# Optimization experiments

Hardware: AMD Instinct MI355X
Metric: run time of the kernel (lower is better)

Reference implementation:

```python
"""Hybrid streaming-encoder trunk layer (Hymba-style parallel head groups).

Each layer splits its mixing width (= D_MODEL) into two head groups that read the
same residual-stream input x (the post-normalised stream):
  group A: differential attention, 4 heads, block-causal chunk mask (CHUNK=64), rotary q/k
  group B: gMLP spatial gating, 4 channel groups, causal lower-triangular 128x128
           position mixing inside 128-position chunks
One combined input projection feeds both groups. The group outputs are concatenated
and passed through one output projection. DeepNorm post-LayerNorm follows, then a gated
MLP with a causal depthwise width-3 convolution on the gate branch, then DeepNorm
post-LayerNorm again.

Inputs: x (BATCH, SEQ, D_MODEL) float32 plus per-layer parameters stacked on a
leading DEPTH axis. Output: (BATCH, SEQ, D_MODEL).
"""
import math
import jax, jax.numpy as jnp
from jax import lax

D_MODEL = 1024
BATCH = 4
SEQ = 8192
DEPTH = 1

CHUNK = 64
Q_BLOCK = 128
ATT_WIDTH = D_MODEL // 2
N_DIFF_HEADS = 4
DIFF_HEAD_DIM = ATT_WIDTH // (2 * N_DIFF_HEADS)
GMLP_WIDTH = D_MODEL - ATT_WIDTH
N_GMLP_GROUPS = 4
GMLP_GROUP_DIM = GMLP_WIDTH // N_GMLP_GROUPS
GMLP_CHUNK = 128
IN_WIDTH = 3 * ATT_WIDTH + 2 * GMLP_WIDTH
D_FF = 2816
CONV_WIDTH = 3
ROPE_THETA = 10000.0
LN_EPS = 1e-5
DEEPNORM_ALPHA = (2 * DEPTH) ** 0.25
DEEPNORM_BETA = (8 * DEPTH) ** -0.25


def layer_norm(x, g, b):
    xf = x.astype(jnp.float32)
    mu = jnp.mean(xf, axis=-1, keepdims=True)
    var = jnp.mean(jnp.square(xf - mu), axis=-1, keepdims=True)
    y = (xf - mu) * lax.rsqrt(var + LN_EPS) * g.astype(jnp.float32) + b.astype(jnp.float32)
    return y.astype(x.dtype)


def rms_norm(x, g):
    xf = x.astype(jnp.float32)
    y = xf * lax.rsqrt(jnp.mean(jnp.square(xf), axis=-1, keepdims=True) + LN_EPS) * g.astype(jnp.float32)
    return y.astype(x.dtype)


def rope_tables(seq_len):
    pos = jnp.arange(seq_len, dtype=jnp.float32)
    inv_freq = 1.0 / (ROPE_THETA ** (jnp.arange(0, DIFF_HEAD_DIM, 2, dtype=jnp.float32) / DIFF_HEAD_DIM))
    ang = pos[:, None] * inv_freq[None, :]
    ang = jnp.concatenate([ang, ang], axis=-1)
    return jnp.cos(ang), jnp.sin(ang)


def apply_rope(t, cos, sin):
    half = DIFF_HEAD_DIM // 2
    t1, t2 = t[..., :half], t[..., half:]
    rot = jnp.concatenate([-t2, t1], axis=-1)
    out = t.astype(jnp.float32) * cos[None, :, None, :] + rot.astype(jnp.float32) * sin[None, :, None, :]
    return out.astype(t.dtype)


def diff_attention(q, k, v, lam, cos, sin):
    """q, k: (B, S, 2H, dh); v: (B, S, H, 2dh) -> (B, S, H, 2dh). Block-causal chunk mask."""
    B, S = q.shape[0], q.shape[1]
    n_blk = S // Q_BLOCK
    q = apply_rope(q, cos, sin) * (DIFF_HEAD_DIM ** -0.5)
    k = apply_rope(k, cos, sin)
    q_blocks = q.reshape(B, n_blk, Q_BLOCK, 2 * N_DIFF_HEADS, DIFF_HEAD_DIM).transpose(1, 0, 3, 2, 4)
    kt = k.transpose(0, 2, 1, 3)
    vt = v.transpose(0, 2, 1, 3)
    k_chunk = jnp.arange(S, dtype=jnp.int32) // CHUNK
    q_chunk = k_chunk.reshape(n_blk, Q_BLOCK)

    def one_block(args):
        q_blk, qc = args
        s = jnp.einsum('bhqd,bhkd->bhqk', q_blk, kt, preferred_element_type=jnp.float32)
        mask = k_chunk[None, :] <= qc[:, None]
        p = jax.nn.softmax(jnp.where(mask, s, -jnp.inf), axis=-1)
        p = p.reshape(B, N_DIFF_HEADS, 2, Q_BLOCK, S)
        a = (p[:, :, 0] - lam * p[:, :, 1]).astype(vt.dtype)
        return jnp.einsum('bhqk,bhkd->bhqd', a, vt)

    o = lax.map(one_block, (q_blocks, q_chunk))
    return o.transpose(1, 0, 3, 2, 4).reshape(B, S, N_DIFF_HEADS, 2 * DIFF_HEAD_DIM)


def spatial_gating(z, ln_g, ln_b, w_s, b_s):
    """gMLP spatial gating. z: (B, S, 2*GMLP_WIDTH) after GELU -> (B, S, GMLP_WIDTH)."""
    B, S = z.shape[0], z.shape[1]
    n_c = S // GMLP_CHUNK
    u, vg = z[..., :GMLP_WIDTH], z[..., GMLP_WIDTH:]
    vg = vg.reshape(B, S, N_GMLP_GROUPS, GMLP_GROUP_DIM)
    vg = layer_norm(vg, ln_g.reshape(N_GMLP_GROUPS, GMLP_GROUP_DIM), ln_b.reshape(N_GMLP_GROUPS, GMLP_GROUP_DIM))
    vg = vg.reshape(B, n_c, GMLP_CHUNK, N_GMLP_GROUPS, GMLP_GROUP_DIM)
    w_causal = jnp.tril(w_s)
    gate = jnp.einsum('gts,bcsgd->bctgd', w_causal, vg) + b_s.T[None, None, :, :, None]
    u = u.reshape(B, n_c, GMLP_CHUNK, N_GMLP_GROUPS, GMLP_GROUP_DIM)
    return (u * gate).reshape(B, S, GMLP_WIDTH)


def causal_dwconv(h, w, b):
    S = h.shape[1]
    hp = jnp.pad(h, ((0, 0), (CONV_WIDTH - 1, 0), (0, 0)))
    y = b
    for j in range(CONV_WIDTH):
        y = y + w[j] * hp[:, j:j + S]
    return y


def setup_inputs(seed: int = 0) -> dict:
    key = jax.random.key(seed)
    ks = jax.random.split(key, 24)
    f32 = jnp.float32
    nrm = lambda k, shape, scale: jax.random.normal(k, shape, f32) * scale
    L = DEPTH
    return {
        "x": jax.random.normal(ks[0], (BATCH, SEQ, D_MODEL), f32),
        "w_in": nrm(ks[1], (L, D_MODEL, IN_WIDTH), D_MODEL ** -0.5),
        "lambda_q1": nrm(ks[2], (L, DIFF_HEAD_DIM), 0.1),
        "lambda_k1": nrm(ks[3], (L, DIFF_HEAD_DIM), 0.1),
        "lambda_q2": nrm(ks[4], (L, DIFF_HEAD_DIM), 0.1),
        "lambda_k2": nrm(ks[5], (L, DIFF_HEAD_DIM), 0.1),
        "subln_g": 1.0 + nrm(ks[6], (L, 2 * DIFF_HEAD_DIM), 0.02),
        "gmlp_ln_g": 1.0 + nrm(ks[7], (L, GMLP_WIDTH), 0.02),
        "gmlp_ln_b": nrm(ks[8], (L, GMLP_WIDTH), 0.02),
        "w_spatial": nrm(ks[9], (L, N_GMLP_GROUPS, GMLP_CHUNK, GMLP_CHUNK), GMLP_CHUNK ** -0.5),
        "b_spatial": 1.0 + nrm(ks[10], (L, N_GMLP_GROUPS, GMLP_CHUNK), 0.02),
        "w_out": nrm(ks[11], (L, D_MODEL, D_MODEL), D_MODEL ** -0.5 * DEEPNORM_BETA),
        "ln1_g": 1.0 + nrm(ks[12], (L, D_MODEL), 0.02),
        "ln1_b": nrm(ks[13], (L, D_MODEL), 0.02),
        "w_gate": nrm(ks[14], (L, D_MODEL, D_FF), D_MODEL ** -0.5),
        "w_up": nrm(ks[15], (L, D_MODEL, D_FF), D_MODEL ** -0.5),
        "conv_w": nrm(ks[16], (L, CONV_WIDTH, D_FF), CONV_WIDTH ** -0.5),
        "conv_b": nrm(ks[17], (L, D_FF), 0.02),
        "w_down": nrm(ks[18], (L, D_FF, D_MODEL), D_FF ** -0.5 * DEEPNORM_BETA),
        "ln2_g": 1.0 + nrm(ks[19], (L, D_MODEL), 0.02),
        "ln2_b": nrm(ks[20], (L, D_MODEL), 0.02),
    }


def reference(x, w_in, lambda_q1, lambda_k1, lambda_q2, lambda_k2, subln_g, gmlp_ln_g, gmlp_ln_b,
              w_spatial, b_spatial, w_out, ln1_g, ln1_b, w_gate, w_up, conv_w, conv_b, w_down,
              ln2_g, ln2_b):
    B, S, _ = x.shape
    cos, sin = rope_tables(S)
    for l in range(DEPTH):
        lambda_init = 0.8 - 0.6 * math.exp(-0.3 * l)
        h = jnp.einsum('bsd,de->bse', x, w_in[l])
        qa = h[..., :ATT_WIDTH].reshape(B, S, 2 * N_DIFF_HEADS, DIFF_HEAD_DIM)
        ka = h[..., ATT_WIDTH:2 * ATT_WIDTH].reshape(B, S, 2 * N_DIFF_HEADS, DIFF_HEAD_DIM)
        va = h[..., 2 * ATT_WIDTH:3 * ATT_WIDTH].reshape(B, S, N_DIFF_HEADS, 2 * DIFF_HEAD_DIM)
        zb = h[..., 3 * ATT_WIDTH:]

        lam = (jnp.exp(jnp.sum(lambda_q1[l].astype(jnp.float32) * lambda_k1[l].astype(jnp.float32)))
               - jnp.exp(jnp.sum(lambda_q2[l].astype(jnp.float32) * lambda_k2[l].astype(jnp.float32)))
               + lambda_init)
        oa = diff_attention(qa, ka, va, lam, cos, sin)
        oa = (rms_norm(oa, subln_g[l]) * (1.0 - lambda_init)).reshape(B, S, ATT_WIDTH)

        ob = spatial_gating(jax.nn.gelu(zb, approximate=False), gmlp_ln_g[l], gmlp_ln_b[l],
                            w_spatial[l], b_spatial[l])

        mix = jnp.einsum('bse,ed->bsd', jnp.concatenate([oa, ob], axis=-1), w_out[l])
        x = layer_norm(DEEPNORM_ALPHA * x + mix, ln1_g[l], ln1_b[l])

        g = jnp.einsum('bsd,df->bsf', x, w_gate[l])
        up = jnp.einsum('bsd,df->bsf', x, w_up[l])
        g = causal_dwconv(g, conv_w[l], conv_b[l])
        f = jnp.einsum('bsf,fd->bsd', jax.nn.silu(g) * up, w_down[l])
        x = layer_norm(DEEPNORM_ALPHA * x + f, ln2_g[l], ln2_b[l])
    return x
```

## Files before the change

kernel.hip:

```cpp
#include <hip/hip_runtime.h>
#include <hip/hip_cooperative_groups.h>
#include <cstdio>
#include <cstdint>
namespace cg = cooperative_groups;
namespace pg8 {
#define PG8_LAS __attribute__((address_space(3)))
typedef unsigned short bf16_t;
typedef short bf16x8 __attribute__((ext_vector_type(8)));
typedef float f32x4 __attribute__((ext_vector_type(4)));
typedef unsigned u32x4 __attribute__((ext_vector_type(4)));
constexpr int BM = 256, BK = 64, HALF = 128, HTB = HALF * BK * 2  , STAGE_BYTES = 8 * HTB, NXCD = 8, WGM = 8;

__host__ __device__ __forceinline__ int lds_byte(int r, int c) { const int st = (r >> 4) * 2 + (c >> 5), rr = r & 15, cc = c & 31, ob = rr * 64 + cc * 2; return st * 1024 + (ob ^ (((ob >> 9) & 1) << 5)); }
__host__ __device__ __forceinline__ void stage_rc(int b, int& R, int& C) { const int st = b / 1024, sb = b % 1024, swz = sb ^ (((sb >> 9) & 1) << 5); R = (st >> 1) * 16 + swz / 64; C = (st & 1) * 32 + (swz % 64) / 2; }
__host__ __device__ __forceinline__ int perm32(int rho) { const int n = rho >> 4, i = rho & 15; return 8 * (i >> 2) + 4 * n + (i & 3); }

struct Unit { int pm, pn; };
struct Gemm { const bf16_t* A; const bf16_t* Bt; int M, N, K; };

struct StaticOrder {
    int nM, nN, nwg, G, c;
    __host__ __device__ void init(int M, int N, int G_, int c_) { nM = M / BM; nN = N / BM; nwg = nM * nN; G = G_; c = c_; }
    __host__ __device__ bool next(int i, Unit& u) const {
        const long L = (long)i * G + c; if (L >= nwg) return false;
        int wgid = (int)L; { const int q = nwg / NXCD, r = nwg % NXCD, xcd = wgid % NXCD, off = wgid / NXCD; wgid = (xcd < r ? xcd * (q + 1) : r * (q + 1) + (xcd - r) * q) + off; }
        const int nig = WGM * nN, gid = wgid / nig, fm = gid * WGM, gsz = (nM - fm) < WGM ? (nM - fm) : WGM;
        u.pm = fm + ((wgid % nig) % gsz); u.pn = (wgid % nig) / gsz; return true;
    }
    __device__ __forceinline__ void a_ready(const Unit&) const {}
    __device__ __forceinline__ void done(const Unit&) const {}
};

__device__ __forceinline__ unsigned cvt_pk_bf16(float lo, float hi) { unsigned r; asm volatile("v_cvt_pk_bf16_f32 %0, %1, %2" : "=v"(r) : "v"(lo), "v"(hi)); return r; }
typedef float f32x2 __attribute__((ext_vector_type(2)));
__device__ __forceinline__ f32x2 gelu_pk(f32x2 v) {
    const f32x2 av = __builtin_elementwise_abs(v), d = av * 0.2316418882f + 1.0f;
    f32x2 t; t.x = __builtin_amdgcn_rcpf(d.x); t.y = __builtin_amdgcn_rcpf(d.y);
    f32x2 q = t * 0.5307027145f + (-0.7265760135f); q = q * t + 0.7107068705f; q = q * t + (-0.142248368f); q = q * t + 0.127414796f; q = q * t;
    const f32x2 s = (v * v) * (-0.72134752044f);
    f32x2 e; e.x = __builtin_amdgcn_exp2f(s.x); e.y = __builtin_amdgcn_exp2f(s.y);
    const f32x2 m = v * (q * e), r = v - m;
    f32x2 o; o.x = v.x < 0.f ? m.x : r.x; o.y = v.y < 0.f ? m.y : r.y; return o;
}
template <class Epi, class Sched, bool ALIGN_EPI = false, bool SP2 = false>
__device__ __forceinline__ void gemm_phase(PG8_LAS unsigned char* lds, const Gemm g, const Sched& S, const Epi& E) {
    const int tid = threadIdx.x, wid = __builtin_amdgcn_readfirstlane(tid >> 6), lane = tid & 63, wr = wid >> 2, wc = wid & 3, fr = lane & 15, fq = lane >> 4;
    const int K = g.K, nt = K / BK;
    unsigned voffA[2], voffB[2];
#pragma unroll
    for (int i = 0; i < 2; ++i) { int R, C; stage_rc(tid * 16 + i * 8192, R, C); const int Rb = Epi::PERM ? ((R & ~31) + perm32(R & 31)) : R;
        voffA[i] = (unsigned)(R * K + C) * 2u; voffB[i] = (unsigned)(Rb * K + C) * 2u; }
    const size_t kstep = (size_t)(BK * 2);
    const size_t hstep = (size_t)HALF * K * 2;
    const size_t tstep = 2 * hstep;
    const unsigned ldsw = (unsigned)wid * 1024u;
    const int aoff = lds_byte(wr * 64 + fr, fq * 8), boff = lds_byte(wc * 32 + fr, fq * 8);
#define PG8_SA(b, h) (((b) * 2 + (h)) * HTB)
#define PG8_SB(b, h) ((4 + (b) * 2 + (h)) * HTB)
#define PG8_STAGE(bufoff, gbase, voff) do { _Pragma("unroll") for (int _i = 0; _i < 2; ++_i) \
        __builtin_amdgcn_global_load_lds((const unsigned*)((const char*)(gbase) + (voff)[_i]), (PG8_LAS unsigned*)(lds + (bufoff) + ldsw + _i * 8192), 16, 0, 0); } while (0)
#define PG8_LDA(dst, b, h) do { _Pragma("unroll") for (int m = 0; m < 4; ++m) _Pragma("unroll") for (int k = 0; k < 2; ++k) dst[m][k] = *(const PG8_LAS bf16x8*)(lds + PG8_SA(b, h) + aoff + m * 2048 + k * 1024); } while (0)
#define PG8_LDB(dst, b, h) do { _Pragma("unroll") for (int n = 0; n < 2; ++n) _Pragma("unroll") for (int k = 0; k < 2; ++k) dst[n][k] = *(const PG8_LAS bf16x8*)(lds + PG8_SB(b, h) + boff + n * 2048 + k * 1024); } while (0)
#define PG8_MMA(ai, bj, At, Bt) do { __builtin_amdgcn_s_setprio(1); _Pragma("unroll") for (int m = 0; m < 4; ++m) _Pragma("unroll") for (int n = 0; n < 2; ++n) _Pragma("unroll") for (int k = 0; k < 2; ++k) \
        acc[ai][bj][m][n] = __builtin_amdgcn_mfma_f32_16x16x32_bf16(Bt[n][k], At[m][k], acc[ai][bj][m][n], 0, 0, 0); __builtin_amdgcn_s_setprio(0); } while (0)
#define PG8_WAIT_V(n) asm volatile("s_waitcnt vmcnt(" #n ")" ::: "memory")
#define PG8_WAIT_L(n) asm volatile("s_waitcnt lgkmcnt(" #n ")" ::: "memory")
#define PG8_BAR __builtin_amdgcn_s_barrier()
#define PG8_SCHED __builtin_amdgcn_sched_barrier(0)
    Unit cur, nxt; int ui = 0;
    if (!S.next(0, cur)) return;
    f32x4 acc[2][2][4][2];
#pragma unroll
    for (int a = 0; a < 2; ++a)
#pragma unroll
        for (int b = 0; b < 2; ++b)
#pragma unroll
            for (int m = 0; m < 4; ++m)
#pragma unroll
                for (int n = 0; n < 2; ++n) acc[a][b][m][n] = (f32x4){0.f, 0.f, 0.f, 0.f};
    bf16x8 At[4][2], B0[2][2], B1[2][2];
    const char* cA = (const char*)g.A + (size_t)cur.pm * tstep; const char* cB = (const char*)g.Bt + (size_t)cur.pn * tstep;
    S.a_ready(cur);
    if constexpr (SP2) {
        PG8_STAGE(PG8_SB(0, 0), cB, voffB); PG8_STAGE(PG8_SB(0, 1), cB + hstep, voffB); PG8_STAGE(PG8_SA(0, 0), cA, voffA); PG8_STAGE(PG8_SA(0, 1), cA + hstep, voffA);
        if (wr == 1) PG8_BAR;
        PG8_WAIT_V(2); PG8_BAR;
        PG8_STAGE(PG8_SB(1, 0), cB + kstep, voffB); PG8_STAGE(PG8_SA(1, 0), cA + kstep, voffA); PG8_STAGE(PG8_SB(1, 1), cB + hstep + kstep, voffB);
        PG8_WAIT_V(6); PG8_BAR;
    } else {
        PG8_STAGE(PG8_SB(0, 0), cB, voffB); PG8_STAGE(PG8_SA(0, 0), cA, voffA); PG8_STAGE(PG8_SB(0, 1), cB + hstep, voffB); PG8_STAGE(PG8_SA(0, 1), cA + hstep, voffA);
        if (wr == 1) PG8_BAR;
        PG8_WAIT_V(4); PG8_BAR;
        PG8_STAGE(PG8_SB(1, 0), cB + kstep, voffB); PG8_STAGE(PG8_SA(1, 0), cA + kstep, voffA); PG8_STAGE(PG8_SB(1, 1), cB + hstep + kstep, voffB);
        PG8_WAIT_V(6); PG8_BAR;
    }
    for (;;) {
        const bool has_next = S.next(ui + 1, nxt);
        const char* nA = has_next ? (const char*)g.A + (size_t)nxt.pm * tstep : cA; const char* nB = has_next ? (const char*)g.Bt + (size_t)nxt.pn * tstep : cB;
        for (int t = 0; t < nt; t += 2) {
            const bool last = (t == nt - 2);
            const char* a1 = cA + (size_t)(t + 1) * kstep;
            const char* a2 = last ? nA : cA + (size_t)(t + 2) * kstep; const char* b2 = last ? nB : cB + (size_t)(t + 2) * kstep;
            const char* a3 = a2 + kstep; const char* b3 = b2 + kstep;
            if (last && has_next) S.a_ready(nxt);
            if constexpr (SP2) {
            PG8_LDB(B0, 0, 0); PG8_LDB(B1, 0, 1); PG8_SCHED; PG8_LDA(At, 0, 0); PG8_STAGE(PG8_SA(1, 1), a1 + hstep, voffA);
            PG8_WAIT_V(8); PG8_WAIT_L(0); PG8_BAR; PG8_MMA(0, 0, At, B0); PG8_MMA(0, 1, At, B1); PG8_BAR; PG8_SCHED;
            PG8_LDA(At, 0, 1); PG8_STAGE(PG8_SB(0, 0), b2, voffB); PG8_STAGE(PG8_SB(0, 1), b2 + hstep, voffB); PG8_STAGE(PG8_SA(0, 0), a2, voffA);
            PG8_WAIT_V(8); PG8_WAIT_L(0); PG8_BAR; PG8_MMA(1, 0, At, B0); PG8_MMA(1, 1, At, B1); PG8_BAR; PG8_SCHED;
            PG8_LDB(B0, 1, 0); PG8_LDB(B1, 1, 1); PG8_SCHED; PG8_LDA(At, 1, 0); PG8_STAGE(PG8_SA(0, 1), a2 + hstep, voffA);
            PG8_WAIT_V(8); PG8_WAIT_L(0); PG8_BAR; PG8_MMA(0, 0, At, B0); PG8_MMA(0, 1, At, B1); PG8_BAR; PG8_SCHED;
            PG8_LDA(At, 1, 1); PG8_STAGE(PG8_SB(1, 0), b3, voffB); PG8_STAGE(PG8_SB(1, 1), b3 + hstep, voffB); PG8_STAGE(PG8_SA(1, 0), a3, voffA);
            PG8_WAIT_V(8); PG8_WAIT_L(0); PG8_BAR; PG8_MMA(1, 0, At, B0); PG8_MMA(1, 1, At, B1); PG8_BAR; PG8_SCHED;
            } else {
            PG8_LDB(B0, 0, 0); PG8_SCHED; PG8_LDA(At, 0, 0); PG8_STAGE(PG8_SA(1, 1), a1 + hstep, voffA);
            PG8_WAIT_L(8); PG8_BAR; PG8_WAIT_L(0); PG8_MMA(0, 0, At, B0); PG8_BAR; PG8_SCHED;
            PG8_LDB(B1, 0, 1); PG8_STAGE(PG8_SB(0, 0), b2, voffB);
            PG8_BAR; PG8_WAIT_L(0); PG8_MMA(0, 1, At, B1); PG8_BAR;
            PG8_LDA(At, 0, 1); PG8_STAGE(PG8_SA(0, 0), a2, voffA);
            PG8_BAR; PG8_WAIT_L(0); PG8_MMA(1, 0, At, B0); PG8_BAR; PG8_SCHED;
            PG8_STAGE(PG8_SB(0, 1), b2 + hstep, voffB);
            PG8_WAIT_V(6); PG8_BAR; PG8_MMA(1, 1, At, B1); PG8_BAR;
            PG8_LDB(B0, 1, 0); PG8_SCHED; PG8_LDA(At, 1, 0); PG8_STAGE(PG8_SA(0, 1), a2 + hstep, voffA);
            PG8_WAIT_L(8); PG8_BAR; PG8_WAIT_L(0); PG8_MMA(0, 0, At, B0); PG8_BAR; PG8_SCHED;
            PG8_LDB(B1, 1, 1); PG8_STAGE(PG8_SB(1, 0), b3, voffB);
            PG8_BAR; PG8_WAIT_L(0); PG8_MMA(0, 1, At, B1); PG8_BAR;
            PG8_LDA(At, 1, 1); PG8_STAGE(PG8_SA(1, 0), a3, voffA);
            PG8_BAR; PG8_WAIT_L(0); PG8_MMA(1, 0, At, B0); PG8_BAR; PG8_SCHED;
            PG8_STAGE(PG8_SB(1, 1), b3 + hstep, voffB);
            PG8_WAIT_V(6); PG8_BAR; PG8_MMA(1, 1, At, B1); PG8_BAR;
            }
        }
        if constexpr (ALIGN_EPI) { if (wr == 0) PG8_BAR; }
        if constexpr (!Epi::AFTER_DRAIN) { E(acc, cur, wr, wc, fr, fq); S.done(cur); }
        if (!has_next) break;
#pragma unroll
        for (int a = 0; a < 2; ++a)
#pragma unroll
            for (int b = 0; b < 2; ++b)
#pragma unroll
                for (int m = 0; m < 4; ++m)
#pragma unroll
                    for (int n = 0; n < 2; ++n) acc[a][b][m][n] = (f32x4){0.f, 0.f, 0.f, 0.f};
        cur = nxt; cA = nA; cB = nB; ++ui;
        if constexpr (ALIGN_EPI) { if (wr == 1) PG8_BAR; }
    }
    PG8_WAIT_V(0);
    if constexpr (!ALIGN_EPI) { if (wr == 0) PG8_BAR; }
    PG8_BAR;
    if constexpr (Epi::AFTER_DRAIN) { E.fused(acc, cur, wr, wc, fr, fq, lds, wid, lane); S.done(cur); }
#undef PG8_SA
#undef PG8_SB
#undef PG8_STAGE
#undef PG8_LDA
#undef PG8_LDB
#undef PG8_MMA
#undef PG8_WAIT_V
#undef PG8_WAIT_L
#undef PG8_BAR
#undef PG8_SCHED
}
}

#ifndef MK_N_LAUNCHES
#define MK_N_LAUNCHES 1
#endif
constexpr int BATCH = 4, SEQ = 8192, DM = 1024, M = BATCH * SEQ, NIN = 2560, FF = 2816, NGU = 2 * FF, QKVP = 1536;
constexpr float LN_EPS = 1e-5f;
constexpr float ALPHA = 1.189207115002721f;
constexpr float C2 = 0.125f * 1.4426950408889634f;
constexpr int NPHASE = 9;
constexpr size_t MiB = 1u << 20;
constexpr size_t WS_WIN = 1 * MiB, WS_WO = 6 * MiB, WS_WGU = 8 * MiB, WS_WD = 19 * MiB, WS_ROPE = 25 * MiB, WS_TRIL = 27 * MiB, WS_X1B = 28 * MiB;
constexpr size_t WS_BIG = 92 * MiB;
constexpr size_t WS_XB = WS_BIG, WS_QKV = WS_BIG + 64 * MiB, WS_Z = WS_BIG + 160 * MiB, WS_CAT = WS_BIG + 224 * MiB;
constexpr size_t WS_G = WS_BIG, WS_U = WS_BIG + 176 * MiB, WS_END = WS_BIG + 352 * MiB;
constexpr int LDS_BYTES = 147456;

#define LAS __attribute__((address_space(3)))
typedef unsigned short bf16_t;
typedef short bf16x8 __attribute__((ext_vector_type(8)));
typedef short s16x4 __attribute__((ext_vector_type(4)));
typedef float f32x4 __attribute__((ext_vector_type(4)));
typedef float f32x2 __attribute__((ext_vector_type(2)));
typedef unsigned u32x4 __attribute__((ext_vector_type(4)));
typedef unsigned u32x2 __attribute__((ext_vector_type(2)));
using pg8::cvt_pk_bf16;
using pg8::Unit;

__device__ __forceinline__ float wave_sum(float v) {
#pragma unroll
    for (int o = 1; o < 64; o <<= 1) v += __shfl_xor(v, o);
    return v;
}
__device__ __forceinline__ float bf2f(unsigned short h) { return __uint_as_float((unsigned)h << 16); }
__device__ __forceinline__ float bflo(unsigned w) { return __uint_as_float(w << 16); }
__device__ __forceinline__ float bfhi(unsigned w) { return __uint_as_float(w & 0xffff0000u); }

struct EpiIn {
    static constexpr bool PERM = true, AFTER_DRAIN = false;
    bf16_t* QKV; bf16_t* Z; const float* rope;
    __device__ __forceinline__ void operator()(const f32x4 (&acc)[2][2][4][2], const Unit& u, int wr, int wc, int fr, int fq) const {
        const int row0 = u.pm * 256 + wr * 64 + fr, colt = u.pn * 256;
#pragma unroll
        for (int ai = 0; ai < 2; ++ai)
#pragma unroll
            for (int m = 0; m < 4; ++m) {
                const int row = row0 + ai * 128 + m * 16;
#pragma unroll
                for (int bj = 0; bj < 2; ++bj) {
                    const int c0 = colt + bj * 128 + wc * 32 + 8 * fq;
                    f32x4 v0 = acc[ai][bj][m][0], v1 = acc[ai][bj][m][1];
                    if (colt < 1024) {
                        const int d = (c0 & 63) >> 1, pos = row & (SEQ - 1);
                        const f32x4 cs = *(const f32x4*)(rope + pos * 64 + d), sn = *(const f32x4*)(rope + pos * 64 + 32 + d);
                        f32x4 lo = v0 * cs - v1 * sn, hi = v1 * cs + v0 * sn;
                        if (colt < 512) { lo = lo * C2; hi = hi * C2; }
                        bf16_t* p = QKV + (size_t)row * QKVP + (c0 & ~63) + d;
                        u32x2 a, b; a.x = cvt_pk_bf16(lo[0], lo[1]); a.y = cvt_pk_bf16(lo[2], lo[3]); b.x = cvt_pk_bf16(hi[0], hi[1]); b.y = cvt_pk_bf16(hi[2], hi[3]);
                        *(u32x2*)p = a; *(u32x2*)(p + 32) = b;
                    } else if (colt < 1536) {
                        u32x4 w; w.x = cvt_pk_bf16(v0[0], v0[1]); w.y = cvt_pk_bf16(v0[2], v0[3]); w.z = cvt_pk_bf16(v1[0], v1[1]); w.w = cvt_pk_bf16(v1[2], v1[3]);
                        *(u32x4*)(QKV + (size_t)row * QKVP + c0) = w;
                    } else {
                        const pg8::f32x2 a = pg8::gelu_pk((pg8::f32x2){v0[0], v0[1]}), b = pg8::gelu_pk((pg8::f32x2){v0[2], v0[3]}), c = pg8::gelu_pk((pg8::f32x2){v1[0], v1[1]}), e = pg8::gelu_pk((pg8::f32x2){v1[2], v1[3]});
                        u32x4 w; w.x = cvt_pk_bf16(a.x, a.y); w.y = cvt_pk_bf16(b.x, b.y); w.z = cvt_pk_bf16(c.x, c.y); w.w = cvt_pk_bf16(e.x, e.y);
                        *(u32x4*)(Z + (size_t)row * 1024 + (c0 - 1536)) = w;
                    }
                }
            }
    }
};
struct EpiRes {
    static constexpr bool PERM = false, AFTER_DRAIN = false;
    const float* base; float* out;
    __device__ __forceinline__ void operator()(const f32x4 (&acc)[2][2][4][2], const Unit& u, int wr, int wc, int fr, int fq) const {
        const int row0 = u.pm * 256 + wr * 64 + fr, col0 = u.pn * 256 + wc * 32 + 4 * fq;
#pragma unroll
        for (int ai = 0; ai < 2; ++ai)
#pragma unroll
            for (int m = 0; m < 4; ++m) {
                const size_t off = (size_t)(row0 + ai * 128 + m * 16) * DM + col0;
#pragma unroll
                for (int bj = 0; bj < 2; ++bj)
#pragma unroll
                    for (int n = 0; n < 2; ++n) { const f32x4 bs = *(const f32x4*)(base + off + bj * 128 + n * 16); *(f32x4*)(out + off + bj * 128 + n * 16) = bs * ALPHA + acc[ai][bj][m][n]; }
            }
    }
};
struct EpiGU {
    static constexpr bool PERM = true, AFTER_DRAIN = false;
    bf16_t* G; bf16_t* U;
    __device__ __forceinline__ void operator()(const f32x4 (&acc)[2][2][4][2], const Unit& u, int wr, int wc, int fr, int fq) const {
        const int row0 = u.pm * 256 + wr * 64 + fr, f0 = u.pn * 128 + wc * 32 + 8 * fq;
#pragma unroll
        for (int ai = 0; ai < 2; ++ai)
#pragma unroll
            for (int m = 0; m < 4; ++m) {
                const size_t off = (size_t)(row0 + ai * 128 + m * 16) * FF + f0;
#pragma unroll
                for (int bj = 0; bj < 2; ++bj) {
                    const f32x4 v0 = acc[ai][bj][m][0], v1 = acc[ai][bj][m][1];
                    u32x4 w; w.x = cvt_pk_bf16(v0[0], v0[1]); w.y = cvt_pk_bf16(v0[2], v0[3]); w.z = cvt_pk_bf16(v1[0], v1[1]); w.w = cvt_pk_bf16(v1[2], v1[3]);
                    *(u32x4*)((bj ? U : G) + off) = w;
                }
            }
    }
};

__device__ __forceinline__ unsigned f2bf(float f) { unsigned u = __builtin_bit_cast(unsigned, f); return (u + 0x7fffu + ((u >> 16) & 1u)) >> 16; }
__device__ __forceinline__ unsigned pk2(float lo, float hi) { return f2bf(lo) | (f2bf(hi) << 16); }
template <int MODE> __device__ __forceinline__ const float* wsrc(const float* W, const float* W2, int j, int& N) {
    if (MODE == 1) { if (j < 1024) { const int jj = j & 63; j = (j - jj) + 32 * ((jj >> 2) & 1) + 4 * (jj >> 3) + (jj & 3); } return W + j; }
    if (MODE == 2) { const int pn = j >> 8, bj = (j >> 7) & 1, f = (pn << 7) + (j & 127); return (bj ? W2 : W) + f; }
    return W + j;
}
template <int MODE> __device__ __forceinline__ void transpose_item(const float* W, const float* W2, int K, int N, int NOUT, bf16_t* WT, LAS float* scr, int item, int lane) {
    const int nblk = NOUT / 32, kb = item / nblk, nb = item % nblk, k0 = 64 * kb, n0 = 32 * nb;
    int Nn = N; const float* src = wsrc<MODE>(W, W2, n0 + (lane & 31), Nn);
#pragma unroll 8
    for (int i = 0; i < 32; ++i) { const int kk = 2 * i + (lane >> 5); scr[kk * 33 + (lane & 31)] = src[(size_t)(k0 + kk) * N]; }
    asm volatile("s_waitcnt lgkmcnt(0)" ::: "memory");
    const int c = lane & 7;
#pragma unroll
    for (int j = 0; j < 4; ++j) { const int n = (lane >> 3) + 8 * j; const LAS float* s = scr + (8 * c) * 33 + n;
        u32x4 o; o.x = pk2(s[0 * 33], s[1 * 33]); o.y = pk2(s[2 * 33], s[3 * 33]); o.z = pk2(s[4 * 33], s[5 * 33]); o.w = pk2(s[6 * 33], s[7 * 33]);
        *(u32x4*)(WT + (size_t)(n0 + n) * K + k0 + 8 * c) = o; }
    asm volatile("s_waitcnt lgkmcnt(0)" ::: "memory");
}
__device__ __forceinline__ void ln_row(const float* in, float* outf, bf16_t* outb, const float* g, const float* b, int lane) {
    const f32x4* xr = (const f32x4*)in + lane;
    f32x4 v[4]; float s = 0.f;
#pragma unroll
    for (int j = 0; j < 4; ++j) { v[j] = xr[64 * j]; s += (v[j].x + v[j].y) + (v[j].z + v[j].w); }
    const float mean = wave_sum(s) * (1.f / DM); float s2 = 0.f;
#pragma unroll
    for (int j = 0; j < 4; ++j) { v[j] = v[j] - mean; s2 += (v[j].x * v[j].x + v[j].y * v[j].y) + (v[j].z * v[j].z + v[j].w * v[j].w); }
    const float rstd = 1.f / sqrtf(wave_sum(s2) * (1.f / DM) + LN_EPS);
#pragma unroll
    for (int j = 0; j < 4; ++j) {
        const f32x4 gv = ((const f32x4*)g)[lane + 64 * j], bv = ((const f32x4*)b)[lane + 64 * j];
        const f32x4 y = v[j] * rstd * gv + bv;
        if (outf) ((f32x4*)outf)[lane + 64 * j] = y;
        if (outb) { u32x2 w; w.x = cvt_pk_bf16(y.x, y.y); w.y = cvt_pk_bf16(y.z, y.w); ((u32x2*)outb)[lane + 64 * j] = w; }
    }
}

namespace att {
constexpr int KB = 8192, VSTR = 288, VB = 64 * VSTR, BUF = 2 * KB + VB;
__device__ __forceinline__ s16x4 vtr(const LAS unsigned char* p) { return __builtin_bit_cast(s16x4, __builtin_amdgcn_ds_read_tr16_b64_v4i16((LAS s16x4*)p)); }

__device__ __forceinline__ void softmax_tile(f32x4 (&s)[4], float& m, float& l, f32x4 (&O)[8], bf16x8 (&P)[2]) {
    float mx = fmaxf(fmaxf(s[0][0], s[0][1]), fmaxf(s[0][2], s[0][3]));
#pragma unroll
    for (int T = 1; T < 4; ++T) mx = fmaxf(mx, fmaxf(fmaxf(s[T][0], s[T][1]), fmaxf(s[T][2], s[T][3])));
    mx = fmaxf(mx, __shfl_xor(mx, 16)); mx = fmaxf(mx, __shfl_xor(mx, 32));
    const float mn = fmaxf(m, mx);
    if (__any(mn > m)) {
        const float a = __builtin_amdgcn_exp2f(m - mn); l *= a;
#pragma unroll
        for (int t = 0; t < 8; ++t) O[t] = O[t] * a;
        m = mn;
    }
    float sum = 0.f; unsigned w[8];
#pragma unroll
    for (int T = 0; T < 4; ++T) {
        const float p0 = __builtin_amdgcn_exp2f(s[T][0] - m), p1 = __builtin_amdgcn_exp2f(s[T][1] - m), p2 = __builtin_amdgcn_exp2f(s[T][2] - m), p3 = __builtin_amdgcn_exp2f(s[T][3] - m);
        sum += (p0 + p1) + (p2 + p3); w[2 * T] = cvt_pk_bf16(p0, p1); w[2 * T + 1] = cvt_pk_bf16(p2, p3);
    }
    l += sum;
    P[0] = __builtin_bit_cast(bf16x8, (u32x4){w[0], w[1], w[2], w[3]});
    P[1] = __builtin_bit_cast(bf16x8, (u32x4){w[4], w[5], w[6], w[7]});
}

__device__ __forceinline__ void unit(LAS unsigned char* lds, const bf16_t* QKV, bf16_t* CAT, const float* subg, float lam, int b, int h, int u) {
    const int tid = threadIdx.x, lane = tid & 63, wid = __builtin_amdgcn_readfirstlane(tid >> 6), l15 = lane & 15, quad = lane >> 4;
    const size_t rowbase = (size_t)b * SEQ;
    const int q0 = 128 * u + 16 * wid, mychunk = q0 >> 6, NT = 2 * u + 2;
    const bf16_t* qp = QKV + (rowbase + q0 + l15) * QKVP + (2 * h) * 64 + 8 * quad;
    bf16x8 q1[2], q2[2];
    q1[0] = *(const bf16x8*)(qp); q1[1] = *(const bf16x8*)(qp + 32); q2[0] = *(const bf16x8*)(qp + 64); q2[1] = *(const bf16x8*)(qp + 96);
    const int skey = tid >> 3, spart = tid & 7, vkey = tid >> 4, vpart = tid & 15;
    const bf16_t* kg = QKV + (rowbase + skey) * QKVP + 512 + (2 * h) * 64 + spart * 8;
    const bf16_t* vg = QKV + (rowbase + vkey) * QKVP + 1024 + h * 128 + vpart * 8;
    const unsigned kl = skey * 128 + 16 * (spart ^ (skey & 7)), vl = 2 * KB + vkey * VSTR + vpart * 16;
    u32x4 rk1, rk2, rv0, rv1;
#define ATT_GLOAD(j) do { const size_t o_ = (size_t)(j) * 64 * QKVP; rk1 = *(const u32x4*)(kg + o_); rk2 = *(const u32x4*)(kg + o_ + 64); rv0 = *(const u32x4*)(vg + o_); rv1 = *(const u32x4*)(vg + o_ + 32 * QKVP); } while (0)
#define ATT_LSTORE(bufi) do { LAS unsigned char* B_ = lds + (bufi) * BUF; *(LAS u32x4*)(B_ + kl) = rk1; *(LAS u32x4*)(B_ + KB + kl) = rk2; *(LAS u32x4*)(B_ + vl) = rv0; *(LAS u32x4*)(B_ + vl + 32 * VSTR) = rv1; } while (0)
    f32x4 O1[8], O2[8];
#pragma unroll
    for (int t = 0; t < 8; ++t) { O1[t] = (f32x4){0.f, 0.f, 0.f, 0.f}; O2[t] = (f32x4){0.f, 0.f, 0.f, 0.f}; }
    float m1 = -INFINITY, m2 = -INFINITY, l1 = 0.f, l2 = 0.f;
    const unsigned koff0 = l15 * 128 + 16 * (quad ^ (l15 & 7)), koff1 = l15 * 128 + 16 * ((4 + quad) ^ (l15 & 7));
    const unsigned voff = 2 * KB + (4 * quad + (l15 >> 2)) * VSTR + (l15 & 3) * 8;
    ATT_GLOAD(0); ATT_LSTORE(0); __syncthreads();
    for (int j = 0; j < NT; ++j) {
        if (j + 1 < NT) ATT_GLOAD(j + 1);
        if (j <= mychunk) {
            const LAS unsigned char* B = lds + (j & 1) * BUF;
            f32x4 s1[4], s2[4];
#pragma unroll
            for (int T = 0; T < 4; ++T) {
                const bf16x8 a0 = *(const LAS bf16x8*)(B + T * 2048 + koff0), a1 = *(const LAS bf16x8*)(B + T * 2048 + koff1);
                const bf16x8 c0 = *(const LAS bf16x8*)(B + KB + T * 2048 + koff0), c1 = *(const LAS bf16x8*)(B + KB + T * 2048 + koff1);
                f32x4 z = (f32x4){0.f, 0.f, 0.f, 0.f};
                s1[T] = __builtin_amdgcn_mfma_f32_16x16x32_bf16(a0, q1[0], z, 0, 0, 0); s1[T] = __builtin_amdgcn_mfma_f32_16x16x32_bf16(a1, q1[1], s1[T], 0, 0, 0);
                s2[T] = __builtin_amdgcn_mfma_f32_16x16x32_bf16(c0, q2[0], z, 0, 0, 0); s2[T] = __builtin_amdgcn_mfma_f32_16x16x32_bf16(c1, q2[1], s2[T], 0, 0, 0);
            }
            bf16x8 P1[2], P2[2];
            softmax_tile(s1, m1, l1, O1, P1);
            softmax_tile(s2, m2, l2, O2, P2);
#pragma unroll
            for (int Td = 0; Td < 8; ++Td)
#pragma unroll
                for (int ks = 0; ks < 2; ++ks) {
                    const s16x4 lo = vtr(B + voff + (32 * ks) * VSTR + 32 * Td), hi = vtr(B + voff + (32 * ks + 16) * VSTR + 32 * Td);
                    const bf16x8 vf = (bf16x8){lo[0], lo[1], lo[2], lo[3], hi[0], hi[1], hi[2], hi[3]};
                    O1[Td] = __builtin_amdgcn_mfma_f32_16x16x32_bf16(vf, P1[ks], O1[Td], 0, 0, 0);
                    O2[Td] = __builtin_amdgcn_mfma_f32_16x16x32_bf16(vf, P2[ks], O2[Td], 0, 0, 0);
                }
        }
        if (j + 1 < NT) ATT_LSTORE((j + 1) & 1);
        __syncthreads();
    }
#undef ATT_GLOAD
#undef ATT_LSTORE
    l1 += __shfl_xor(l1, 16); l1 += __shfl_xor(l1, 32); l2 += __shfl_xor(l2, 16); l2 += __shfl_xor(l2, 32);
    const float r1 = 1.f / l1, r2 = lam / l2; float ss = 0.f;
#pragma unroll
    for (int t = 0; t < 8; ++t) { O1[t] = O1[t] * r1 - O2[t] * r2; ss += (O1[t][0] * O1[t][0] + O1[t][1] * O1[t][1]) + (O1[t][2] * O1[t][2] + O1[t][3] * O1[t][3]); }
    ss += __shfl_xor(ss, 16); ss += __shfl_xor(ss, 32);
    const float rn = 0.8f / sqrtf(ss * (1.f / 128.f) + LN_EPS);
    bf16_t* op = CAT + (rowbase + q0 + l15) * DM + h * 128 + 4 * quad;
#pragma unroll
    for (int t = 0; t < 8; ++t) { const f32x4 gv = *(const f32x4*)(subg + 16 * t + 4 * quad); const f32x4 y = O1[t] * rn * gv;
        u32x2 w; w.x = cvt_pk_bf16(y[0], y[1]); w.y = cvt_pk_bf16(y[2], y[3]); *(u32x2*)(op + 16 * t) = w; }
}
}

namespace gm {
constexpr int VSTR = 288;
__device__ __forceinline__ void unit(LAS unsigned char* lds, const bf16_t* Z, bf16_t* CAT, const bf16_t* TRIL, const float* lng, const float* lnb, const float* bs, int b, int c, int g) {
    const int tid = threadIdx.x, lane = tid & 63, wid = __builtin_amdgcn_readfirstlane(tid >> 6), l15 = lane & 15, quad = lane >> 4;
    const size_t row0 = (size_t)b * SEQ + 128 * c;
    {
        const int s = tid >> 2, seg = tid & 3;
        const bf16_t* zp = Z + (row0 + s) * 1024 + 512 + 128 * g + 32 * seg;
        float v[32];
#pragma unroll
        for (int i = 0; i < 4; ++i) { const u32x4 w = *(const u32x4*)(zp + 8 * i);
            v[8 * i + 0] = bflo(w.x); v[8 * i + 1] = bfhi(w.x); v[8 * i + 2] = bflo(w.y); v[8 * i + 3] = bfhi(w.y); v[8 * i + 4] = bflo(w.z); v[8 * i + 5] = bfhi(w.z); v[8 * i + 6] = bflo(w.w); v[8 * i + 7] = bfhi(w.w); }
        float sm = 0.f;
#pragma unroll
        for (int i = 0; i < 32; ++i) sm += v[i];
        sm += __shfl_xor(sm, 1); sm += __shfl_xor(sm, 2);
        const float mean = sm * (1.f / 128.f); float q = 0.f;
#pragma unroll
        for (int i = 0; i < 32; ++i) { v[i] -= mean; q += v[i] * v[i]; }
        q += __shfl_xor(q, 1); q += __shfl_xor(q, 2);
        const float rstd = 1.f / sqrtf(q * (1.f / 128.f) + LN_EPS);
        const float* gp = lng + 128 * g + 32 * seg; const float* bp = lnb + 128 * g + 32 * seg;
#pragma unroll
        for (int i = 0; i < 4; ++i) {
            const f32x4 g0 = *(const f32x4*)(gp + 8 * i), g1 = *(const f32x4*)(gp + 8 * i + 4), b0 = *(const f32x4*)(bp + 8 * i), b1 = *(const f32x4*)(bp + 8 * i + 4);
            u32x4 w;
            w.x = cvt_pk_bf16(v[8 * i + 0] * rstd * g0[0] + b0[0], v[8 * i + 1] * rstd * g0[1] + b0[1]);
            w.y = cvt_pk_bf16(v[8 * i + 2] * rstd * g0[2] + b0[2], v[8 * i + 3] * rstd * g0[3] + b0[3]);
            w.z = cvt_pk_bf16(v[8 * i + 4] * rstd * g1[0] + b1[0], v[8 * i + 5] * rstd * g1[1] + b1[1]);
            w.w = cvt_pk_bf16(v[8 * i + 6] * rstd * g1[2] + b1[2], v[8 * i + 7] * rstd * g1[3] + b1[3]);
            *(LAS u32x4*)(lds + s * VSTR + (32 * seg + 8 * i) * 2) = w;
        }
    }
    __syncthreads();
    const int t = 16 * wid + l15;
    f32x4 acc[8];
#pragma unroll
    for (int i = 0; i < 8; ++i) acc[i] = (f32x4){0.f, 0.f, 0.f, 0.f};
    const bf16_t* wp = TRIL + ((size_t)(g * 128 + t)) * 128 + 8 * quad;
    const unsigned voff = (8 * quad + (l15 >> 2)) * VSTR + (l15 & 3) * 8;
#pragma unroll
    for (int ks = 0; ks < 4; ++ks) {
        if (32 * ks <= 16 * wid + 15) {
            const bf16x8 wf = *(const bf16x8*)(wp + 32 * ks);
#pragma unroll
            for (int Td = 0; Td < 8; ++Td) {
                const s16x4 lo = att::vtr(lds + voff + (32 * ks) * VSTR + 32 * Td), hi = att::vtr(lds + voff + (32 * ks + 4) * VSTR + 32 * Td);
                const bf16x8 vf = (bf16x8){lo[0], lo[1], lo[2], lo[3], hi[0], hi[1], hi[2], hi[3]};
                acc[Td] = __builtin_amdgcn_mfma_f32_16x16x32_bf16(vf, wf, acc[Td], 0, 0, 0);
            }
        }
    }
    const float bt = bs[g * 128 + t];
    const bf16_t* up = Z + (row0 + t) * 1024 + 128 * g + 4 * quad;
    bf16_t* op = CAT + (row0 + t) * DM + 512 + 128 * g + 4 * quad;
#pragma unroll
    for (int Td = 0; Td < 8; ++Td) {
        const u32x2 uw = *(const u32x2*)(up + 16 * Td);
        u32x2 w; w.x = cvt_pk_bf16(bflo(uw.x) * (acc[Td][0] + bt), bfhi(uw.x) * (acc[Td][1] + bt)); w.y = cvt_pk_bf16(bflo(uw.y) * (acc[Td][2] + bt), bfhi(uw.y) * (acc[Td][3] + bt));
        *(u32x2*)(op + 16 * Td) = w;
    }
    __syncthreads();
}
}

struct Args { const float* in[21]; float* out; unsigned char* ws; int ph_lo, ph_hi; };
enum { I_X = 0, I_WIN, I_LQ1, I_LK1, I_LQ2, I_LK2, I_SUBG, I_GLNG, I_GLNB, I_WSP, I_BSP, I_WOUT, I_LN1G, I_LN1B, I_WGATE, I_WUP, I_CONVW, I_CONVB, I_WDOWN, I_LN2G, I_LN2B };

__global__ void __launch_bounds__(512, 2) fwd(Args a) {
    extern __shared__ __attribute__((aligned(16))) unsigned char lds_raw[];
    LAS unsigned char* lds = (LAS unsigned char*)lds_raw;
    cg::grid_group grid = cg::this_grid();
    const int tid = threadIdx.x, lane = tid & 63, wave = __builtin_amdgcn_readfirstlane(tid >> 6);
    const int G = gridDim.x, bx = blockIdx.x;
    const int vcu = (G % 8 == 0) ? (bx % 8) * (G / 8) + bx / 8 : bx;
    unsigned char* ws = a.ws;
    bf16_t* WinT = (bf16_t*)(ws + WS_WIN); bf16_t* WoT = (bf16_t*)(ws + WS_WO); bf16_t* WguT = (bf16_t*)(ws + WS_WGU); bf16_t* WdT = (bf16_t*)(ws + WS_WD);
    float* ROPE = (float*)(ws + WS_ROPE); bf16_t* TRIL = (bf16_t*)(ws + WS_TRIL); bf16_t* X1B = (bf16_t*)(ws + WS_X1B);
    bf16_t* XB = (bf16_t*)(ws + WS_XB); bf16_t* QKV = (bf16_t*)(ws + WS_QKV); bf16_t* Zb = (bf16_t*)(ws + WS_Z); bf16_t* CAT = (bf16_t*)(ws + WS_CAT);
    bf16_t* Gb = (bf16_t*)(ws + WS_G); bf16_t* Ub = (bf16_t*)(ws + WS_U);
    const int lo = a.ph_lo, hi = a.ph_hi;
#define IN(k) (lo <= (k) && (k) < hi)
#define SEAM(k) do { if (IN(k) && IN((k) + 1)) grid.sync(); } while (0)

    if (IN(0)) {
        LAS float* scr = (LAS float*)(lds + wave * 16384);
        const int gw = vcu * 8 + wave, NGW = G * 8;
        constexpr int I_IN = (DM / 64) * (NIN / 32), I_O = (DM / 64) * (DM / 32), I_GU = (DM / 64) * (NGU / 32), I_D = (FF / 64) * (DM / 32);
        for (int it = gw; it < I_IN + I_O + I_GU + I_D; it += NGW) {
            int r = it;
            if (r < I_IN) { transpose_item<1>(a.in[I_WIN], nullptr, DM, NIN, NIN, WinT, scr, r, lane); continue; } r -= I_IN;
            if (r < I_O) { transpose_item<0>(a.in[I_WOUT], nullptr, DM, DM, DM, WoT, scr, r, lane); continue; } r -= I_O;
            if (r < I_GU) { transpose_item<2>(a.in[I_WGATE], a.in[I_WUP], DM, FF, NGU, WguT, scr, r, lane); continue; } r -= I_GU;
            transpose_item<0>(a.in[I_WDOWN], nullptr, FF, DM, DM, WdT, scr, r, lane);
        }
        const size_t gt = (size_t)bx * 512 + tid, NTH = (size_t)G * 512;
        for (size_t i = gt; i < (size_t)M * DM / 4; i += NTH) { const f32x4 v = ((const f32x4*)a.in[I_X])[i]; u32x2 w; w.x = cvt_pk_bf16(v.x, v.y); w.y = cvt_pk_bf16(v.z, v.w); ((u32x2*)XB)[i] = w; }
        for (size_t i = gt; i < (size_t)SEQ * 32; i += NTH) {
            const int pos = (int)(i >> 5), k = (int)(i & 31);
            const float inv = 1.0f / powf(10000.0f, (float)k * (1.0f / 32.0f));
            const float ang = (float)pos * inv;
            const double tw = 6.283185307179586476925; const double ad = (double)ang; const double n = __builtin_rint(ad * (1.0 / tw)); const float r = (float)(ad - n * tw);
            ROPE[pos * 64 + k] = cosf(r); ROPE[pos * 64 + 32 + k] = sinf(r);
        }
        for (size_t i = gt; i < (size_t)4 * 128 * 128; i += NTH) { const int s = (int)(i & 127), t = (int)((i >> 7) & 127); TRIL[i] = (bf16_t)f2bf(s <= t ? a.in[I_WSP][i] : 0.f); }
    }
    SEAM(0);
    if (IN(1)) {
        pg8::Gemm g{XB, WinT, M, NIN, DM}; pg8::StaticOrder S; S.init(M, NIN, G, bx);
        EpiIn E{QKV, Zb, ROPE};
        pg8::gemm_phase<EpiIn, pg8::StaticOrder, true, true>(lds, g, S, E);
    }
    SEAM(1);
    if (IN(2)) {
        float d1 = 0.f, d2 = 0.f;
        for (int i = 0; i < 64; ++i) { d1 += a.in[I_LQ1][i] * a.in[I_LK1][i]; d2 += a.in[I_LQ2][i] * a.in[I_LK2][i]; }
        const float lam = expf(d1) - expf(d2) + 0.2f;
        for (int sl = vcu; sl < 256; sl += G) {
            const int bh = sl >> 4, s = sl & 15;
            for (int i = 0; i < 4; ++i) { const int u = (i == 0) ? s : (i == 1) ? 31 - s : (i == 2) ? 32 + s : 63 - s; att::unit(lds, QKV, CAT, a.in[I_SUBG], lam, bh >> 2, bh & 3, u); }
        }
        for (int u = vcu; u < 1024; u += G) gm::unit(lds, Zb, CAT, TRIL, a.in[I_GLNG], a.in[I_GLNB], a.in[I_BSP], u >> 8, (u >> 2) & 63, u & 3);
    }
    SEAM(2);
    if (IN(3)) {
        pg8::Gemm g{CAT, WoT, M, DM, DM}; pg8::StaticOrder S; S.init(M, DM, G, bx);
        EpiRes E{a.in[I_X], a.out};
        pg8::gemm_phase<EpiRes, pg8::StaticOrder, true, true>(lds, g, S, E);
    }
    SEAM(3);
    if (IN(4)) { for (int m = vcu * 8 + wave; m < M; m += G * 8) ln_row(a.out + (size_t)m * DM, a.out + (size_t)m * DM, X1B + (size_t)m * DM, a.in[I_LN1G], a.in[I_LN1B], lane); }
    SEAM(4);
    if (IN(5)) {
        pg8::Gemm g{X1B, WguT, M, NGU, DM}; pg8::StaticOrder S; S.init(M, NGU, G, bx);
        EpiGU E{Gb, Ub};
        pg8::gemm_phase<EpiGU, pg8::StaticOrder, true, true>(lds, g, S, E);
    }
    SEAM(5);
    if (IN(6)) {
        const float* cw = a.in[I_CONVW]; const float* cb = a.in[I_CONVB];
        for (int task = bx * 512 + tid; task < (M / 32) * (FF / 8); task += G * 512) {
            const int cgp = task % (FF / 8), rr = task / (FF / 8), f0 = 8 * cgp, r0 = 32 * rr;
            float w0[8], w1[8], w2[8], bb[8], gm2[8], gm1[8];
#pragma unroll
            for (int i = 0; i < 8; ++i) { w0[i] = cw[f0 + i]; w1[i] = cw[FF + f0 + i]; w2[i] = cw[2 * FF + f0 + i]; bb[i] = cb[f0 + i]; }
            if ((r0 & (SEQ - 1)) != 0) {
                const u32x4 a2 = *(const u32x4*)(Gb + (size_t)(r0 - 2) * FF + f0), a1 = *(const u32x4*)(Gb + (size_t)(r0 - 1) * FF + f0);
                gm2[0] = bflo(a2.x); gm2[1] = bfhi(a2.x); gm2[2] = bflo(a2.y); gm2[3] = bfhi(a2.y); gm2[4] = bflo(a2.z); gm2[5] = bfhi(a2.z); gm2[6] = bflo(a2.w); gm2[7] = bfhi(a2.w);
                gm1[0] = bflo(a1.x); gm1[1] = bfhi(a1.x); gm1[2] = bflo(a1.y); gm1[3] = bfhi(a1.y); gm1[4] = bflo(a1.z); gm1[5] = bfhi(a1.z); gm1[6] = bflo(a1.w); gm1[7] = bfhi(a1.w);
            } else {
#pragma unroll
                for (int i = 0; i < 8; ++i) { gm2[i] = 0.f; gm1[i] = 0.f; }
            }
#pragma unroll 4
            for (int r = 0; r < 32; ++r) {
                const size_t off = (size_t)(r0 + r) * FF + f0;
                const u32x4 gw = *(const u32x4*)(Gb + off), uw = *(const u32x4*)(Ub + off);
                float gc[8], uu[8], o[8];
                gc[0] = bflo(gw.x); gc[1] = bfhi(gw.x); gc[2] = bflo(gw.y); gc[3] = bfhi(gw.y); gc[4] = bflo(gw.z); gc[5] = bfhi(gw.z); gc[6] = bflo(gw.w); gc[7] = bfhi(gw.w);
                uu[0] = bflo(uw.x); uu[1] = bfhi(uw.x); uu[2] = bflo(uw.y); uu[3] = bfhi(uw.y); uu[4] = bflo(uw.z); uu[5] = bfhi(uw.z); uu[6] = bflo(uw.w); uu[7] = bfhi(uw.w);
#pragma unroll
                for (int i = 0; i < 8; ++i) {
                    const float y = bb[i] + w0[i] * gm2[i] + w1[i] * gm1[i] + w2[i] * gc[i];
                    const float sg = __builtin_amdgcn_rcpf(1.0f + __builtin_amdgcn_exp2f(-1.4426950408889634f * y));
                    o[i] = y * sg * uu[i]; gm2[i] = gm1[i]; gm1[i] = gc[i];
                }
                u32x4 w; w.x = cvt_pk_bf16(o[0], o[1]); w.y = cvt_pk_bf16(o[2], o[3]); w.z = cvt_pk_bf16(o[4], o[5]); w.w = cvt_pk_bf16(o[6], o[7]);
                *(u32x4*)(Ub + off) = w;
            }
        }
    }
    SEAM(6);
    if (IN(7)) {
        pg8::Gemm g{Ub, WdT, M, DM, FF}; pg8::StaticOrder S; S.init(M, DM, G, bx);
        EpiRes E{a.out, a.out};
        pg8::gemm_phase<EpiRes, pg8::StaticOrder, true, true>(lds, g, S, E);
    }
    SEAM(7);
    if (IN(8)) { for (int m = vcu * 8 + wave; m < M; m += G * 8) ln_row(a.out + (size_t)m * DM, a.out + (size_t)m * DM, nullptr, a.in[I_LN2G], a.in[I_LN2B], lane); }
#undef IN
#undef SEAM
}

extern "C" void kernel_launch(void* const* d_in, const int* in_sizes, int n_in, void* d_out, int out_size, void* d_ws, size_t ws_size, hipStream_t stream) {
    static int grid = 0;
    if (grid == 0) {
        if (n_in != 21 || in_sizes[0] != M * DM || out_size != M * DM || ws_size < WS_END) { fprintf(stderr, "kernel_launch: unexpected shapes (n_in %d, in0 %d, out %d, ws %zu)\n", n_in, n_in > 0 ? in_sizes[0] : -1, out_size, ws_size); grid = -1; return; }
        int dev = 0, cus = 0, per_cu = 0;
        hipGetDevice(&dev); hipDeviceGetAttribute(&cus, hipDeviceAttributeMultiprocessorCount, dev);
        hipFuncSetAttribute((const void*)fwd, hipFuncAttributeMaxDynamicSharedMemorySize, LDS_BYTES);
        if (hipOccupancyMaxActiveBlocksPerMultiprocessor(&per_cu, (const void*)fwd, 512, LDS_BYTES) != hipSuccess || per_cu < 1) per_cu = 1;
        (void)hipGetLastError();
        grid = cus * per_cu;
        if (grid <= 0) grid = 256;
    }
    if (grid < 0) return;
    Args a{};
    for (int i = 0; i < 21; ++i) a.in[i] = (const float*)d_in[i];
    a.out = (float*)d_out; a.ws = (unsigned char*)d_ws;
#if MK_N_LAUNCHES == 1
    a.ph_lo = 0; a.ph_hi = NPHASE;
    void* args[] = {&a};
    hipError_t e = hipLaunchCooperativeKernel((const void*)fwd, dim3(grid), dim3(512), args, LDS_BYTES, stream);
    if (e != hipSuccess) fprintf(stderr, "cooperative launch failed: %s (grid %d)\n", hipGetErrorString(e), grid);
#else
    for (int p = 0; p < NPHASE; ++p) { a.ph_lo = p; a.ph_hi = p + 1; hipLaunchKernelGGL(fwd, dim3(grid), dim3(512), LDS_BYTES, stream, a); }
#endif
}
```

Baseline: 1.895 ms.

## Replace cooperative grid.sync with hierarchical per-XCD atomic barrier between phases

Replaces grid.sync at phase seams after the first with a two-level barrier. Workgroups first arrive on a per-XCD counter, then one leader per XCD arrives on a top-level counter, and generation words are spun on with s_sleep. The barrier words live at the start of the workspace and are zeroed in phase 0. The aim is to cut the cost and cross-XCD contention of grid-wide syncs in the persistent kernel. In exchange it adds spin timeouts, relies on the hardware XCC id register, and has a possible overlap between the barrier words and other workspace buffers at offset 0.

```diff
diff --git a/kernel.hip b/kernel.hip
--- a/kernel.hip
+++ b/kernel.hip
@@ -463,6 +463,75 @@
 }
 }
 
+#define RLX_AGENT __ATOMIC_RELAXED, __HIP_MEMORY_SCOPE_AGENT
+#define XB_TMO      128
+#define XB_XCNT(j)  (256  + 64 * (j))
+#define XB_XSUB(j)  (1280 + 64 * (j))
+#define XB_XGEN(j)  (2304 + 64 * (j))
+#define XB_TOP      3328
+#define XB_TOPGEN   3392
+#define XCD_BAR_WORDS 3456
+#define XB_SPIN_CAP (1u << 18)
+
+__device__ __forceinline__ unsigned xb_ld(unsigned* p)              { return __hip_atomic_load(p, __ATOMIC_RELAXED, __HIP_MEMORY_SCOPE_AGENT); }
+__device__ __forceinline__ unsigned xb_add(unsigned* p, unsigned v) { return __hip_atomic_fetch_add(p, v, __ATOMIC_RELAXED, __HIP_MEMORY_SCOPE_AGENT); }
+__device__ __forceinline__ unsigned xb_xcc_id() { return (unsigned)__builtin_amdgcn_s_getreg((3 << 11) | 20) & 0xFu; }
+#define XB_SPIN(cond, bar) do { unsigned _sp = 0; while (cond) { __builtin_amdgcn_s_sleep(1); \
+    if ((++_sp & 255u) == 0u) { if (xb_ld(&(bar)[XB_TMO])) break; if (_sp > XB_SPIN_CAP) { atomicAdd(&(bar)[XB_TMO], 1u); break; } } } } while (0)
+
+struct XcdBarrier {
+    unsigned* bar; unsigned x;
+    volatile LAS unsigned* st;
+};
+
+__device__ __forceinline__ XcdBarrier xcd_barrier_post(unsigned* bar, volatile LAS unsigned* st) {
+    XcdBarrier b; b.bar = bar; b.x = xb_xcc_id(); b.st = st;
+    if (threadIdx.x == 0) (void)xb_add(&bar[XB_XCNT(b.x)], 1u);
+    return b;
+}
+__device__ __forceinline__ void xcd_barrier_complete(unsigned* bar, unsigned x, unsigned& nloc, unsigned& nx) {
+    const unsigned G = gridDim.x * gridDim.y * gridDim.z;
+    unsigned sum, cnt, mine, sp = 0u;
+    for (;;) {
+        sum = 0u; cnt = 0u; mine = 0u;
+#pragma unroll
+        for (unsigned j = 0; j < 16; ++j) { const unsigned c = xb_ld(&bar[XB_XCNT(j)]); sum += c; cnt += (c > 0u) ? 1u : 0u; mine = (j == x) ? c : mine; }
+        if (sum == G) break;
+        __builtin_amdgcn_s_sleep(1);
+        if ((++sp & 255u) == 0u) { if (xb_ld(&bar[XB_TMO])) break; if (sp > XB_SPIN_CAP) { atomicAdd(&bar[XB_TMO], 1u); break; } }
+    }
+    nloc = mine > 0u ? mine : 1u; nx = cnt > 0u ? cnt : 1u;
+}
+
+__device__ __forceinline__ void xcd_barrier(const XcdBarrier& b) {
+    asm volatile("s_waitcnt vmcnt(0)" ::: "memory");
+    __syncthreads();
+    if (threadIdx.x == 0) {
+        unsigned* bar = b.bar;
+        __builtin_amdgcn_s_waitcnt(0);
+        unsigned nloc = b.st[0], nx = b.st[1];
+        if (nloc == 0u) { xcd_barrier_complete(bar, b.x, nloc, nx); b.st[0] = nloc; b.st[1] = nx; }
+        const unsigned old = xb_add(&bar[XB_XSUB(b.x)], 1u);
+        const unsigned gen = old / nloc;
+        if (old + 1u == (gen + 1u) * nloc) {
+            __builtin_amdgcn_fence(__ATOMIC_RELEASE, "agent");
+            asm volatile("s_waitcnt vmcnt(0)" ::: "memory");
+            const unsigned og = xb_add(&bar[XB_TOP], 1u);
+            const unsigned tg = og / nx;
+            if (og + 1u == (tg + 1u) * nx) xb_add(&bar[XB_TOPGEN], 1u);
+            else XB_SPIN(xb_ld(&bar[XB_TOPGEN]) == tg, bar);
+            __builtin_amdgcn_fence(__ATOMIC_ACQUIRE, "agent");
+            xb_add(&bar[XB_XGEN(b.x)], 1u);
+            asm volatile("s_waitcnt vmcnt(0)" ::: "memory");
+        } else {
+            XB_SPIN(xb_ld(&bar[XB_XGEN(b.x)]) == gen, bar);
+            __builtin_amdgcn_fence(__ATOMIC_ACQUIRE, "agent");
+            asm volatile("s_waitcnt vmcnt(0)" ::: "memory");
+        }
+    }
+    __syncthreads();
+}
+
 struct Args { const float* in[21]; float* out; unsigned char* ws; int ph_lo, ph_hi; };
 enum { I_X = 0, I_WIN, I_LQ1, I_LK1, I_LQ2, I_LK2, I_SUBG, I_GLNG, I_GLNB, I_WSP, I_BSP, I_WOUT, I_LN1G, I_LN1B, I_WGATE, I_WUP, I_CONVW, I_CONVB, I_WDOWN, I_LN2G, I_LN2B };
 
@@ -480,9 +549,15 @@
     bf16_t* Gb = (bf16_t*)(ws + WS_G); bf16_t* Ub = (bf16_t*)(ws + WS_U);
     const int lo = a.ph_lo, hi = a.ph_hi;
 #define IN(k) (lo <= (k) && (k) < hi)
-#define SEAM(k) do { if (IN(k) && IN((k) + 1)) grid.sync(); } while (0)
+#define SEAM(k) do { if (IN(k) && IN((k) + 1)) { if ((k) == 0) { grid.sync(); bar = xcd_barrier_post(barw, MISC + 8); } else xcd_barrier(bar); } } while (0)
+    unsigned* barw = (unsigned*)ws;
+    volatile LAS unsigned* MISC = (volatile LAS unsigned*)(lds + 131072 + 320);
+    if (tid < 32) MISC[tid] = 0u;
+    __syncthreads();
+    XcdBarrier bar; bar.bar = barw; bar.x = 0; bar.st = MISC + 8;
 
     if (IN(0)) {
+        if (bx == 0) for (int i = tid; i < XCD_BAR_WORDS; i += 512) barw[i] = 0u;
         LAS float* scr = (LAS float*)(lds + wave * 16384);
         const int gw = vcu * 8 + wave, NGW = G * 8;
         constexpr int I_IN = (DM / 64) * (NIN / 32), I_O = (DM / 64) * (DM / 32), I_GU = (DM / 64) * (NGU / 32), I_D = (FF / 64) * (DM / 32);
```

Measured after the change: 1.732 ms. 1.09x faster.
